# Performance work log

Measured on AMD Instinct MI355X. Metric: run time of the kernel, lower is better.

The kernel has to match this reference:

```python
"""Two layers of a bidirectional hybrid encoder trunk with parallel gated token mixers.

Each layer (sandwich-normalised sub-layers):
  h   = RMSNorm_pre(x)
  z   = h @ W_in  (one combined projection; columns split into HGRN2 q / f_fwd / f_bwd /
        i / output-gate, gMLP u|v, and the two branch merge gates)
  A   = bidirectional HGRN2 (chunkwise gated linear recurrence with 128x128 state per head)
  Bm  = chunked gMLP spatial gating unit (128-position mixing matrix per channel group)
  mix = (sigmoid(gate_a) * (A @ W_a) + sigmoid(gate_b) * (Bm @ W_b)) @ W_out
  x   = x + RMSNorm_post(mix)
  x   = x + RMSNorm_post(SwiGLU(RMSNorm_pre(x)))
  x   = x + (p[l] @ W_ple) * sigmoid(x @ W_ple_gate)
Inputs: x (BATCH, SEQ, D_MODEL), p (DEPTH, BATCH, SEQ, 256), per-layer weights stacked on a
leading DEPTH axis. Output: (BATCH, SEQ, D_MODEL).
"""
import jax, jax.numpy as jnp
from jax import lax
import numpy as np

D_MODEL = 1024
BATCH = 2
SEQ = 16384
DEPTH = 2

HG_HEADS = 8
HG_KEY_DIM = 128
HG_VAL_DIM = D_MODEL // HG_HEADS
HG_KEY = HG_HEADS * HG_KEY_DIM
HG_VAL = HG_HEADS * HG_VAL_DIM
HG_CHUNK = 64
SG_GROUPS = 8
SG_GROUP_DIM = 64
SG_WIDTH = SG_GROUPS * SG_GROUP_DIM
SG_CHUNK = 128
FFN_HIDDEN = ((8 * D_MODEL // 3 + 255) // 256) * 256
PLE_DIM = 256
EPS = 1e-6
IN_SPLITS = (HG_KEY, HG_KEY, HG_KEY, HG_VAL, HG_VAL, SG_WIDTH, SG_WIDTH, D_MODEL, D_MODEL)
N_IN = HG_KEY * 3 + HG_VAL * 2 + SG_WIDTH * 2 + D_MODEL * 2


def rms_norm(x, g):
    xf = x.astype(jnp.float32)
    y = xf * lax.rsqrt(jnp.mean(xf * xf, axis=-1, keepdims=True) + EPS)
    return (y * g.astype(jnp.float32)).astype(x.dtype)


def layer_norm(x, g, b):
    xf = x.astype(jnp.float32)
    mu = jnp.mean(xf, axis=-1, keepdims=True)
    xc = xf - mu
    y = xc * lax.rsqrt(jnp.mean(xc * xc, axis=-1, keepdims=True) + EPS)
    return (y * g.astype(jnp.float32) + b.astype(jnp.float32)).astype(x.dtype)


def layer_lower_bounds(gamma):
    sm = jax.nn.softmax(gamma.astype(jnp.float32), axis=0)
    return jnp.cumsum(sm, axis=0) - sm[0:1]


def _to_chunks(t):
    b, s, h, d = t.shape
    return t.reshape(b, s // HG_CHUNK, HG_CHUNK, h, d).transpose(1, 0, 3, 2, 4)


def hgrn2_direction(q, k, v, logf):
    """Chunkwise S_t = diag(f_t) S_{t-1} + k_t v_t^T, o_t = S_t^T q_t (forward in time).
    q, k, logf: (B, S, H, Dk) float32; v: (B, S, H, Dv). Returns (B, S, H, Dv)."""
    bsz, s, h, dk = q.shape
    dv = v.shape[-1]
    mask = jnp.tril(jnp.ones((HG_CHUNK, HG_CHUNK), dtype=jnp.float32))

    def step(state, inp):
        qc, kc, vc, gc = inp
        b = jnp.cumsum(gc, axis=2)
        o_inter = jnp.einsum('bhtk,bhkv->bhtv', qc * jnp.exp(b), state)
        diff = b[:, :, :, None, :] - b[:, :, None, :, :]
        decay = jnp.exp(jnp.minimum(diff, 0.0)) * mask[:, :, None]
        scores = jnp.einsum('bhtk,bhsk,bhtsk->bhts', qc, kc, decay)
        o_intra = jnp.einsum('bhts,bhsv->bhtv', scores, vc)
        b_last = b[:, :, -1:, :]
        new_state = (jnp.exp(b_last[:, :, 0, :])[..., None] * state
                     + jnp.einsum('bhsk,bhsv->bhkv', kc * jnp.exp(b_last - b), vc))
        return new_state, o_inter + o_intra

    init = jnp.zeros((bsz, h, dk, dv), jnp.float32)
    _, o = lax.scan(step, init, (_to_chunks(q), _to_chunks(k), _to_chunks(v), _to_chunks(logf)))
    return o.transpose(1, 0, 3, 2, 4).reshape(bsz, s, h, dv)


def hgrn2_mixer(zq, zf_fwd, zf_bwd, zi, zg, lb_f, lb_b, norm_g):
    """Bidirectional HGRN2 with separate forget gates / lower bounds per direction."""
    bsz, s, _ = zq.shape
    f32 = jnp.float32
    tiny = jnp.finfo(f32).tiny
    q = jax.nn.silu(zq.astype(f32)).reshape(bsz, s, HG_HEADS, HG_KEY_DIM)
    v = zi.astype(f32).reshape(bsz, s, HG_HEADS, HG_VAL_DIM)

    def gates(zf, lb):
        zf = zf.astype(f32)
        f = lb + (1.0 - lb) * jax.nn.sigmoid(zf)
        logf = jnp.log(jnp.maximum(f, tiny))
        k = (1.0 - lb) * jax.nn.sigmoid(-zf)
        return (k.reshape(bsz, s, HG_HEADS, HG_KEY_DIM), logf.reshape(bsz, s, HG_HEADS, HG_KEY_DIM))

    k_f, logf_f = gates(zf_fwd, lb_f)
    k_b, logf_b = gates(zf_bwd, lb_b)
    o_fwd = hgrn2_direction(q, k_f, v, logf_f)
    o_bwd = hgrn2_direction(q[:, ::-1], k_b[:, ::-1], v[:, ::-1], logf_b[:, ::-1])[:, ::-1]
    o = o_fwd + o_bwd
    o = rms_norm(o, norm_g.reshape(HG_HEADS, HG_VAL_DIM)).reshape(bsz, s, HG_VAL)
    return (o * jax.nn.silu(zg.astype(f32))).astype(zq.dtype)


def spatial_gating(zu, zv, w_s, b_s, ln_g, ln_b):
    """gMLP SGU over chunks of SG_CHUNK positions, full (bidirectional) position mixing per group."""
    bsz, s, _ = zu.shape
    u = jax.nn.gelu(zu, approximate=False)
    v = layer_norm(jax.nn.gelu(zv, approximate=False), ln_g, ln_b)
    vr = v.reshape(bsz, s // SG_CHUNK, SG_CHUNK, SG_GROUPS, SG_GROUP_DIM)
    sg = jnp.einsum('gts,bcsge->bctge', w_s, vr) + b_s.T[None, None, :, :, None]
    return u * sg.reshape(bsz, s, SG_WIDTH)


def setup_inputs(seed: int = 0) -> dict:
    key = jax.random.key(seed)
    ks = jax.random.split(key, 24)
    f32 = jnp.float32

    def nrm(k, shape, scale):
        return jax.random.normal(k, shape, f32) * scale

    def gain(k, shape):
        return 1.0 + 0.05 * jax.random.normal(k, shape, f32)

    return {
        "x": nrm(ks[0], (BATCH, SEQ, D_MODEL), 1.0),
        "p": nrm(ks[1], (DEPTH, BATCH, SEQ, PLE_DIM), 1.0),
        "norm_mix_pre": gain(ks[2], (DEPTH, D_MODEL)),
        "w_in": nrm(ks[3], (DEPTH, D_MODEL, N_IN), D_MODEL ** -0.5),
        "lb_gamma_fwd": nrm(ks[4], (DEPTH, HG_KEY), 0.1),
        "lb_gamma_bwd": nrm(ks[5], (DEPTH, HG_KEY), 0.1),
        "hg_norm": gain(ks[6], (DEPTH, HG_VAL)),
        "sg_w": nrm(ks[7], (DEPTH, SG_GROUPS, SG_CHUNK, SG_CHUNK), SG_CHUNK ** -0.5),
        "sg_b": gain(ks[8], (DEPTH, SG_GROUPS, SG_CHUNK)),
        "sg_ln_g": gain(ks[9], (DEPTH, SG_WIDTH)),
        "sg_ln_b": nrm(ks[10], (DEPTH, SG_WIDTH), 0.02),
        "w_a": nrm(ks[11], (DEPTH, HG_VAL, D_MODEL), HG_VAL ** -0.5),
        "w_b": nrm(ks[12], (DEPTH, SG_WIDTH, D_MODEL), SG_WIDTH ** -0.5),
        "w_out": nrm(ks[13], (DEPTH, D_MODEL, D_MODEL), D_MODEL ** -0.5),
        "norm_mix_post": gain(ks[14], (DEPTH, D_MODEL)),
        "norm_ffn_pre": gain(ks[15], (DEPTH, D_MODEL)),
        "w_gate": nrm(ks[16], (DEPTH, D_MODEL, FFN_HIDDEN), D_MODEL ** -0.5),
        "w_up": nrm(ks[17], (DEPTH, D_MODEL, FFN_HIDDEN), D_MODEL ** -0.5),
        "w_down": nrm(ks[18], (DEPTH, FFN_HIDDEN, D_MODEL), FFN_HIDDEN ** -0.5),
        "norm_ffn_post": gain(ks[19], (DEPTH, D_MODEL)),
        "w_ple": nrm(ks[20], (DEPTH, PLE_DIM, D_MODEL), PLE_DIM ** -0.5),
        "w_ple_gate": nrm(ks[21], (DEPTH, D_MODEL, D_MODEL), D_MODEL ** -0.5),
    }


def reference(x, p, norm_mix_pre, w_in, lb_gamma_fwd, lb_gamma_bwd, hg_norm, sg_w, sg_b,
              sg_ln_g, sg_ln_b, w_a, w_b, w_out, norm_mix_post, norm_ffn_pre, w_gate, w_up,
              w_down, norm_ffn_post, w_ple, w_ple_gate):
    lb_fwd_all = layer_lower_bounds(lb_gamma_fwd)
    lb_bwd_all = layer_lower_bounds(lb_gamma_bwd)
    offsets = [int(o) for o in np.cumsum(IN_SPLITS)[:-1]]
    for l in range(DEPTH):
        h = rms_norm(x, norm_mix_pre[l])
        z = jnp.einsum('bsd,dn->bsn', h, w_in[l])
        zq, zf_f, zf_b, zi, zg, zu, zv, ga, gb = jnp.split(z, offsets, axis=-1)
        a_out = hgrn2_mixer(zq, zf_f, zf_b, zi, zg, lb_fwd_all[l], lb_bwd_all[l], hg_norm[l])
        b_out = spatial_gating(zu, zv, sg_w[l], sg_b[l], sg_ln_g[l], sg_ln_b[l])
        merged = (jax.nn.sigmoid(ga) * jnp.einsum('bsv,vd->bsd', a_out, w_a[l])
                  + jax.nn.sigmoid(gb) * jnp.einsum('bsw,wd->bsd', b_out, w_b[l]))
        mix = jnp.einsum('bsd,de->bse', merged, w_out[l])
        x = x + rms_norm(mix, norm_mix_post[l])
        h2 = rms_norm(x, norm_ffn_pre[l])
        ff = jnp.einsum('bsf,fd->bsd',
                        jax.nn.silu(jnp.einsum('bsd,df->bsf', h2, w_gate[l]))
                        * jnp.einsum('bsd,df->bsf', h2, w_up[l]), w_down[l])
        x = x + rms_norm(ff, norm_ffn_post[l])
        x = x + (jnp.einsum('bse,ed->bsd', p[l], w_ple[l])
                 * jax.nn.sigmoid(jnp.einsum('bsd,de->bse', x, w_ple_gate[l])))
    return x
```

## Files before the change

### kernel.hip

```cpp
#include <hip/hip_runtime.h>
#include <cstdio>
#include <cstdint>
namespace pg8 {
#define PG8_LAS __attribute__((address_space(3)))
typedef unsigned short bf16_t;
typedef short bf16x8 __attribute__((ext_vector_type(8)));
typedef float f32x4 __attribute__((ext_vector_type(4)));
typedef unsigned u32x4 __attribute__((ext_vector_type(4)));
constexpr int BM = 256, BK = 64, HALF = 128, HTB = HALF * BK * 2  , STAGE_BYTES = 8 * HTB, NXCD = 8, WGM = 4;

__host__ __device__ __forceinline__ int lds_byte(int r, int c) { const int st = (r >> 4) * 2 + (c >> 5), rr = r & 15, cc = c & 31, ob = rr * 64 + cc * 2; return st * 1024 + (ob ^ (((ob >> 9) & 1) << 5)); }
__host__ __device__ __forceinline__ void stage_rc(int b, int& R, int& C) { const int st = b / 1024, sb = b % 1024, swz = sb ^ (((sb >> 9) & 1) << 5); R = (st >> 1) * 16 + swz / 64; C = (st & 1) * 32 + (swz % 64) / 2; }
__host__ __device__ __forceinline__ int perm32(int rho) { const int n = rho >> 4, i = rho & 15; return 8 * (i >> 2) + 4 * n + (i & 3); }

struct Unit { int pm, pn; };
struct Gemm { const bf16_t* A; const bf16_t* Bt; int M, N, K; };

struct StaticOrder {
    int nM, nN, nwg, G, c;
    __host__ __device__ void init(int M, int N, int G_, int c_) { nM = M / BM; nN = N / BM; nwg = nM * nN; G = G_; c = c_; }
    __host__ __device__ bool next(int i, Unit& u) const {
        const long L = (long)i * G + c; if (L >= nwg) return false;
        int wgid = (int)L; { const int q = nwg / NXCD, r = nwg % NXCD, xcd = wgid % NXCD, off = wgid / NXCD; wgid = (xcd < r ? xcd * (q + 1) : r * (q + 1) + (xcd - r) * q) + off; }
        const int nig = WGM * nN, gid = wgid / nig, fm = gid * WGM, gsz = (nM - fm) < WGM ? (nM - fm) : WGM;
// ... 239 lines not shown
#pragma unroll
        for (int ai = 0; ai < 2; ++ai)
#pragma unroll
            for (int m = 0; m < 4; ++m) {
                const int row = u.pm * 256 + ai * 128 + wr * 64 + m * 16 + fr;
#pragma unroll
                for (int bj = 0; bj < 2; ++bj) {
                    const int c = u.pn * 256 + bj * 128 + wc * 32 + 8 * fq - cbase;
                    f32x4 lo = acc[ai][bj][m][0], hi = acc[ai][bj][m][1];
                    if (KIND == 4) {
                        const f32x4 l0 = *(const f32x4*)(lb + c), l1 = *(const f32x4*)(lb + c + 4);
                        float r[8];
                        if (lb0) {
#pragma unroll
                            for (int i = 0; i < 4; ++i) {
                                r[i] = fmaxf(-__log2f(1.f + __builtin_amdgcn_exp2f(-1.44269504089f * lo[i])), -126.f);
                                r[4 + i] = fmaxf(-__log2f(1.f + __builtin_amdgcn_exp2f(-1.44269504089f * hi[i])), -126.f);
                            }
                        } else {
#pragma unroll
                        for (int i = 0; i < 4; ++i) {
                            const float f0 = l0[i] + (1.f - l0[i]) * sigm(lo[i]); r[i] = __log2f(fmaxf(f0, 1.17549435e-38f));
                            const float f1 = l1[i] + (1.f - l1[i]) * sigm(hi[i]); r[4 + i] = __log2f(fmaxf(f1, 1.17549435e-38f));
                        }
                        }
                        u32x4 v; v.x = f2h(r[0]) | (f2h(r[1]) << 16); v.y = f2h(r[2]) | (f2h(r[3]) << 16); v.z = f2h(r[4]) | (f2h(r[5]) << 16); v.w = f2h(r[6]) | (f2h(r[7]) << 16);
                        *(u32x4*)((unsigned short*)(w + dst) + (size_t)row * ld + c) = v;
                    } else {
#pragma unroll
                        for (int i = 0; i < 4; ++i) {
                            if (KIND == 1) { lo[i] = siluf(lo[i]); hi[i] = siluf(hi[i]); }
                            if (KIND == 2) { lo[i] = geluf(lo[i]); hi[i] = geluf(hi[i]); }
                            if (KIND == 3) { lo[i] = sigm(lo[i]); hi[i] = sigm(hi[i]); }
                        }
                        st8bf((bf16*)(w + dst) + (size_t)row * ld + c, lo, hi);
                    }
                }
            }
    }
    __device__ __forceinline__ void operator()(const pg8::f32x4 (&acc)[2][2][4][2], const pg8::Unit& u, int wr, int wc, int fr, int fq) const {
        { int t_ = threadIdx.x; asm volatile("" : "+v"(t_)); const int w_ = __builtin_amdgcn_readfirstlane(t_ >> 6), l_ = t_ & 63; wr = w_ >> 2; wc = w_ & 3; fr = l_ & 15; fq = l_ >> 4; }
        unsigned char* w = ws; asm volatile("" : "+s"(w));
        const int sg = u.pn >> 1;
        const float* lbt = (const float*)(w + WS_LBT);
        if (sg < 2) seg<1>(w, WS_Q, D, 0, nullptr, acc, u, wr, wc, fr, fq);
        else if (sg < 4) seg<4>(w, WS_LF, D, 1024, lbt, acc, u, wr, wc, fr, fq);
        else if (sg < 6) seg<4>(w, WS_LB, D, 2048, lbt + 1024, acc, u, wr, wc, fr, fq);
        else if (sg < 8) seg<0>(w, WS_V, D, 3072, nullptr, acc, u, wr, wc, fr, fq);
        else if (sg < 10) seg<1>(w, WS_ZG, D, 4096, nullptr, acc, u, wr, wc, fr, fq);
        else if (sg == 10) seg<2>(w, WS_U, SGWD, 5120, nullptr, acc, u, wr, wc, fr, fq);
        else if (sg == 11) seg<2>(w, WS_GV, SGWD, 5632, nullptr, acc, u, wr, wc, fr, fq);
        else if (sg < 14) seg<3>(w, WS_SA, D, 6144, nullptr, acc, u, wr, wc, fr, fq);
        else seg<3>(w, WS_SB, D, 7168, nullptr, acc, u, wr, wc, fr, fq);
    }
};
struct FG2 { unsigned char* ws;
    __device__ __forceinline__ void operator()(unsigned char* w, int row, int col, f32x4 lo, f32x4 hi) const {
        f32x4 a, b; ld8bf((const bf16*)(w + WS_SA) + (size_t)row * D + col, a, b); st8bf((bf16*)(w + WS_Q) + (size_t)row * D + col, lo * a, hi * b); } };
struct FG3 { unsigned char* ws;
    __device__ __forceinline__ void operator()(unsigned char* w, int row, int col, f32x4 lo, f32x4 hi) const {
        f32x4 a, b, c, d; ld8bf((const bf16*)(w + WS_SB) + (size_t)row * D + col, a, b); bf16* m1 = (bf16*)(w + WS_Q) + (size_t)row * D + col; ld8bf(m1, c, d); st8bf(m1, c + lo * a, d + hi * b); } };
struct FStore { unsigned char* ws; size_t off;
    __device__ __forceinline__ void operator()(unsigned char* w, int row, int col, f32x4 lo, f32x4 hi) const { st8bf((bf16*)(w + off) + (size_t)row * D + col, lo, hi); } };
struct FSig { unsigned char* ws;
    __device__ __forceinline__ void operator()(unsigned char* w, int row, int col, f32x4 lo, f32x4 hi) const {
#pragma unroll
        for (int i = 0; i < 4; ++i) { lo[i] = sigm(lo[i]); hi[i] = sigm(hi[i]); }
        st8bf((bf16*)(w + WS_MIX) + (size_t)row * D + col, lo, hi); } };
struct FG8 { unsigned char* ws; float* X;
    __device__ __forceinline__ void operator()(unsigned char* w, int row, int col, f32x4 lo, f32x4 hi) const {
        f32x4 a, b; ld8bf((const bf16*)(w + WS_MIX) + (size_t)row * D + col, a, b);
        float* xp = X + (size_t)row * D + col; const f32x4 x0 = *(const f32x4*)xp, x1 = *(const f32x4*)(xp + 4);
        *(f32x4*)xp = x0 + lo * a; *(f32x4*)(xp + 4) = x1 + hi * b; } };

template <class Epi, bool ALIGN = true> __device__ __forceinline__ void run_gemm(LAS unsigned char* lds, const bf16* A, const bf16* Bt, int M, int N, int K, const Epi& E, int tid, int bid) {
    pg8::Gemm g{A, Bt, M, N, K}; pg8::StaticOrder S; S.init(M, N, (int)gridDim.x, bid);
    pg8::gemm_phase<Epi, pg8::StaticOrder, ALIGN, true>(lds, g, S, E, tid);
}

__device__ __forceinline__ void transpose_item(const float* W, int K, int N, bf16* WT, int mode, LAS float* scr, int item, int lane) {
    const int nblk = N / 32, kb = item / nblk, nb = item % nblk, k0 = 64 * kb, n0 = 32 * nb;
    const int r0 = mode == 0 ? n0 : (256 * (n0 >> 7) + (n0 & 127) + (mode == 2 ? 128 : 0));
#pragma unroll 8
    for (int i = 0; i < 32; ++i) { const int kk = 2 * i + (lane >> 5); scr[kk * 33 + (lane & 31)] = __builtin_nontemporal_load(W + (size_t)(k0 + kk) * N + n0 + (lane & 31)); }
    asm volatile("s_waitcnt lgkmcnt(0)" ::: "memory");
    const int c = lane & 7;
#pragma unroll
    for (int j = 0; j < 4; ++j) { const int n = (lane >> 3) + 8 * j; const LAS float* s = scr + (8 * c) * 33 + n;
        u32x4 o; o.x = pk2(s[0 * 33], s[1 * 33]); o.y = pk2(s[2 * 33], s[3 * 33]); o.z = pk2(s[4 * 33], s[5 * 33]); o.w = pk2(s[6 * 33], s[7 * 33]);
        *(u32x4*)(WT + (size_t)(r0 + n) * K + k0 + 8 * c) = o; }
    asm volatile("s_waitcnt lgkmcnt(0)" ::: "memory");
}

struct Args { const float* in[22]; float* out; unsigned char* ws; int ph_lo, ph_hi; };

__device__ __forceinline__ void prologue(const __attribute__((address_space(4))) Args* a, unsigned char* ws, int l, LAS unsigned char* lds, int tid, int wave, int lane) {
    LAS float* scr = (LAS float*)(lds + wave * 16384);
    const int gw = blockIdx.x * 8 + wave, NGW = gridDim.x * 8;
    constexpr int I_IN = 16 * 256, I_A = 16 * 32, I_B = 8 * 32, I_O = 16 * 32, I_G = 16 * 88, I_D = 44 * 32, I_PG = 16 * 32, I_PL = 4 * 32;
    constexpr int NIT = I_IN + I_A + I_B + I_O + 2 * I_G + I_D + I_PG + I_PL;
    for (int it = gw; it < NIT; it += NGW) {
        int r = it;
        if (r < I_IN) { transpose_item(a->in[3] + (size_t)l * D * NIN, D, NIN, (bf16*)(ws + W_IN), 0, scr, r, lane); continue; } r -= I_IN;
        if (r < I_A) { transpose_item(a->in[11] + (size_t)l * D * D, D, D, (bf16*)(ws + W_A), 0, scr, r, lane); continue; } r -= I_A;
        if (r < I_B) { transpose_item(a->in[12] + (size_t)l * SGWD * D, SGWD, D, (bf16*)(ws + W_B), 0, scr, r, lane); continue; } r -= I_B;
        if (r < I_O) { transpose_item(a->in[13] + (size_t)l * D * D, D, D, (bf16*)(ws + W_O), 0, scr, r, lane); continue; } r -= I_O;
        if (r < I_G) { transpose_item(a->in[16] + (size_t)l * D * FF, D, FF, (bf16*)(ws + W_GU), 1, scr, r, lane); continue; } r -= I_G;
        if (r < I_G) { transpose_item(a->in[17] + (size_t)l * D * FF, D, FF, (bf16*)(ws + W_GU), 2, scr, r, lane); continue; } r -= I_G;
        if (r < I_D) { transpose_item(a->in[18] + (size_t)l * FF * D, FF, D, (bf16*)(ws + W_DN), 0, scr, r, lane); continue; } r -= I_D;
        if (r < I_PG) { transpose_item(a->in[21] + (size_t)l * D * D, D, D, (bf16*)(ws + W_PG), 0, scr, r, lane); continue; } r -= I_PG;
        transpose_item(a->in[20] + (size_t)l * PLE * D, PLE, D, (bf16*)(ws + W_PL), 0, scr, r, lane);
    }
    const int gt = blockIdx.x * 512 + tid, NGT = gridDim.x * 512;
    for (int i = gt; i < 2048; i += NGT) {
        const float* gm = a->in[i < 1024 ? 4 : 5]; const int c = i & 1023;
        ((float*)(ws + WS_LBT))[i] = (l == 0) ? 0.f : 1.f / (1.f + __expf(gm[c] - gm[1024 + c]));
    }
    for (int i = gt; i < 8 * 128 * 128 / 2; i += NGT) {
        const float* s = a->in[7] + (size_t)l * 131072 + 2 * i;
        ((unsigned*)(ws + WS_SGW))[i] = pk2(s[0], s[1]);
    }
}

__device__ __forceinline__ void ldrow8(const float* p, f32x4& a, f32x4& b) { a = *(const f32x4*)p; b = *(const f32x4*)(p + 4); }
__device__ __forceinline__ float sq8(const f32x4& a, const f32x4& b) { return (a[0] * a[0] + a[1] * a[1]) + (a[2] * a[2] + a[3] * a[3]) + (b[0] * b[0] + b[1] * b[1]) + (b[2] * b[2] + b[3] * b[3]); }
__device__ __forceinline__ void rows_r0(const float* xin, const float* g, bf16* H, int row0, int nrows, int wave, int lane) {
    const int gw = blockIdx.x * 8 + wave, NGW = gridDim.x * 8;
    f32x4 ga[2], gb[2];
#pragma unroll
    for (int j = 0; j < 2; ++j) ldrow8(g + 8 * lane + 512 * j, ga[j], gb[j]);
    for (int m = gw; m < nrows; m += NGW) {
        const float* xr = xin + (size_t)(row0 + m) * D + 8 * lane; f32x4 va[2], vb[2]; float s = 0.f;
#pragma unroll
        for (int j = 0; j < 2; ++j) { ldrow8(xr + 512 * j, va[j], vb[j]); s += sq8(va[j], vb[j]); }
        const float r = rsqrtf(wave_sum(s) * (1.f / D) + EPS);
        bf16* o = H + (size_t)m * D + 8 * lane;
#pragma unroll
        for (int j = 0; j < 2; ++j) st8bf(o + 512 * j, va[j] * r * ga[j], vb[j] * r * gb[j]);
    }
}
__device__ __forceinline__ void rows_r12(const float* xin, float* xout, const bf16* Y, const float* g1, const float* g2, bf16* Hout, const float* prow, bf16* PB, int wave, int lane) {
    const int gw = blockIdx.x * 8 + wave, NGW = gridDim.x * 8;
    for (int m = gw; m < T; m += NGW) {
        const float* xr = xin + (size_t)m * D + 8 * lane; const bf16* yr = Y + (size_t)m * D + 8 * lane;
        f32x4 va[2], vb[2], ya[2], yb[2]; float s = 0.f;
#pragma unroll
        for (int j = 0; j < 2; ++j) { ldrow8(xr + 512 * j, va[j], vb[j]); ld8bf(yr + 512 * j, ya[j], yb[j]); s += sq8(ya[j], yb[j]); }
        f32x4 pv; if (prow) pv = *(const f32x4*)(prow + (size_t)m * PLE + 4 * lane);
        const float r = rsqrtf(wave_sum(s) * (1.f / D) + EPS);
        float s2 = 0.f;
#pragma unroll
        for (int j = 0; j < 2; ++j) { f32x4 ga, gb; ldrow8(g1 + 8 * lane + 512 * j, ga, gb); va[j] = va[j] + ya[j] * r * ga; vb[j] = vb[j] + yb[j] * r * gb;
            float* xo = xout + (size_t)m * D + 8 * lane + 512 * j; *(f32x4*)xo = va[j]; *(f32x4*)(xo + 4) = vb[j];
            s2 += sq8(va[j], vb[j]); }
        bf16* o = Hout + (size_t)m * D + 8 * lane;
        if (g2) {
            const float r2 = rsqrtf(wave_sum(s2) * (1.f / D) + EPS);
#pragma unroll
            for (int j = 0; j < 2; ++j) { f32x4 ga, gb; ldrow8(g2 + 8 * lane + 512 * j, ga, gb); st8bf(o + 512 * j, va[j] * r2 * ga, vb[j] * r2 * gb); }
        } else {
#pragma unroll
            for (int j = 0; j < 2; ++j) st8bf(o + 512 * j, va[j], vb[j]);
        }
        if (prow) { u32x2 w; w.x = pk2(pv[0], pv[1]); w.y = pk2(pv[2], pv[3]); *(u32x2*)(PB + (size_t)m * PLE + 4 * lane) = w; }
    }
}

// ... 133 lines not shown
                for (int j = 0; j < 2; ++j) {
                    const int vb = 2 * (wid & 1) + j;
#pragma unroll
                    for (int i = 0; i < 16; ++i) S[j][i] *= DV[kb * 32 + rowf(i, hh)];
#pragma unroll
                    for (int kk = 0; kk < 4; ++kk) {
                        const bf16x8 a = *(const LAS bf16x8*)(lds + L_KDT + ((kb * 32 + r) * LDT + kk * 16 + 8 * hh) * 2);
                        const bf16x8 b = *(const LAS bf16x8*)(lds + L_VT + ((vb * 32 + r) * LDT + kk * 16 + 8 * hh) * 2);
                        S[j] = MFMA32(a, b, S[j]);
                    }
                }
            }
                LBAR();
            }
            f32x16 o;
            if (OUT) {
#pragma unroll
                for (int i = 0; i < 16; ++i) o[i] = 0.f;
#pragma unroll
                for (int kk = 0; kk < 8; ++kk) {
                    const bf16x8 a = *(const LAS bf16x8*)(lds + L_QD + ((otb * 32 + r) * LDQ + kk * 16 + 8 * hh) * 2);
                    const bf16x8 b = *(const LAS bf16x8*)(lds + L_ST + ((ovb * 32 + r) * LDQ + kk * 16 + 8 * hh) * 2);
                    o = MFMA32(a, b, o);
                }
#pragma unroll
                for (int kk = 0; kk < 4; ++kk) {
                    const bf16x8 a = *(const LAS bf16x8*)(lds + L_P + ((otb * 32 + r) * LDT + kk * 16 + 8 * hh) * 2);
                    const bf16x8 b = *(const LAS bf16x8*)(lds + L_VT + ((ovb * 32 + r) * LDT + kk * 16 + 8 * hh) * 2);
                    o = MFMA32(a, b, o);
                }
            }
            if (!OUT || wid < 4) {
                const int kb = wid >> 1;
#pragma unroll
                for (int j = 0; j < 2; ++j) {
                    const int vb = 2 * (wid & 1) + j;
#pragma unroll
                    for (int i = 0; i < 16; ++i) S[j][i] *= DV[kb * 32 + rowf(i, hh)];
#pragma unroll
                    for (int kk = 0; kk < 4; ++kk) {
                        const bf16x8 a = *(const LAS bf16x8*)(lds + L_KDT + ((kb * 32 + r) * LDT + kk * 16 + 8 * hh) * 2);
                        const bf16x8 b = *(const LAS bf16x8*)(lds + L_VT + ((vb * 32 + r) * LDT + kk * 16 + 8 * hh) * 2);
                        S[j] = MFMA32(a, b, S[j]);
                    }
                }
            }
            if (OUT) {
                LAS float* STG = (LAS float*)(lds + L_QS);
#pragma unroll
                for (int i = 0; i < 16; ++i) STG[(otb * 32 + rowf(i, hh)) * LDSTG + ovc] = o[i];
                LBAR();
#pragma unroll
                for (int j = 0; j < 2; ++j) {
                    const int tau = ftau + 32 * j;
                    f32x4 a = *(const LAS f32x4*)(STG + tau * LDSTG + fv0), b = *(const LAS f32x4*)(STG + tau * LDSTG + fv0 + 4);
                    if (dir == 0) {
                        st8bf(AOp + (unsigned)((tok0 + tau) * D + h * 128 + fv0), a, b);
                    } else {
                        f32x4 fa, fb, za, zb;
                        { const u32x4 w = aoraw[j];
                          fa[0] = __uint_as_float(w.x << 16); fa[1] = __uint_as_float(w.x & 0xffff0000u); fa[2] = __uint_as_float(w.y << 16); fa[3] = __uint_as_float(w.y & 0xffff0000u);
                          fb[0] = __uint_as_float(w.z << 16); fb[1] = __uint_as_float(w.z & 0xffff0000u); fb[2] = __uint_as_float(w.w << 16); fb[3] = __uint_as_float(w.w & 0xffff0000u); }
                        { const u32x4 w = zgraw[j];
                          za[0] = __uint_as_float(w.x << 16); za[1] = __uint_as_float(w.x & 0xffff0000u); za[2] = __uint_as_float(w.y << 16); za[3] = __uint_as_float(w.y & 0xffff0000u);
                          zb[0] = __uint_as_float(w.z << 16); zb[1] = __uint_as_float(w.z & 0xffff0000u); zb[2] = __uint_as_float(w.w << 16); zb[3] = __uint_as_float(w.w & 0xffff0000u); }
                        a = a + fa; b = b + fb;
                        float ss = (a[0] * a[0] + a[1] * a[1]) + (a[2] * a[2] + a[3] * a[3]) + (b[0] * b[0] + b[1] * b[1]) + (b[2] * b[2] + b[3] * b[3]);
                        ss = row16_sum(ss);
                        const float rstd = rsqrtf(ss * (1.f / 128.f) + EPS);
                        const f32x4 g0 = *(const f32x4*)(hgn_l + h * 128 + fv0), g1 = *(const f32x4*)(hgn_l + h * 128 + fv0 + 4);
                        st8bf(AOp + (unsigned)((tok0 + 63 - tau) * D + h * 128 + fv0), a * rstd * g0 * za, b * rstd * g1 * zb);
                    }
                }
            }
            LBAR();
        }
        if (!OUT) {
            const int r = lane & 31, hh = lane >> 5, kb = wid >> 1;
#pragma unroll
            for (int j = 0; j < 2; ++j) { const int vc = (2 * (wid & 1) + j) * 32 + r;
#pragma unroll
                for (int i = 0; i < 16; ++i) sp[(kb * 32 + rowf(i, hh)) * 128 + vc] = S[j][i]; }
            if (wid == 0) *(f32x2*)(DSEG + ((h * 2 + dir) * NSEG + seg) * 128 + 2 * lane) = (f32x2){__builtin_amdgcn_exp2f(dsa), __builtin_amdgcn_exp2f(dsb)};
        }
    }
}

__device__ __forceinline__ void scan_combine(unsigned char* ws, int tid) {
    float* SEG = (float*)(ws + WS_SEG); const float* DSEG = (const float*)(ws + WS_DSEG);
    const int gt = blockIdx.x * 512 + tid, NGT = gridDim.x * 512;
    for (int e = gt; e < 16 * 16384; e += NGT) {
        const int hd = e >> 14, kv = e & 16383, k = kv >> 7, dir = hd & 1;
        float* base = SEG + (size_t)hd * NSEG * 16384 + kv; const float* db = DSEG + hd * NSEG * 128 + k;
        float tv[NSEG], dv[NSEG];
#pragma unroll
        for (int st = 0; st < NSEG; ++st) { tv[st] = base[(size_t)st * 16384]; dv[st] = db[st * 128]; }
        float s = 0.f;
        if (dir == 0) {
#pragma unroll
            for (int st = 0; st < NSEG; ++st) { base[(size_t)st * 16384] = s; s = dv[st] * s + tv[st]; }
        } else {
#pragma unroll
            for (int st = NSEG - 1; st >= 0; --st) { base[(size_t)st * 16384] = s; s = dv[st] * s + tv[st]; }
        }
    }
}

__device__ __forceinline__ void sgu_item(LAS unsigned char* lds, unsigned char* ws, const float* lng, const float* lnb, const float* sgb, int item, int tid, int wid, int lane) {
    const int cidx = item >> 1, half = item & 1, tok0 = cidx * 128;
    const int r = lane & 31, hh = lane >> 5;
    const bf16* GV = (const bf16*)(ws + WS_GV); const bf16* U = (const bf16*)(ws + WS_U); bf16* BO = (bf16*)(ws + WS_BO); const bf16* SGW = (const bf16*)(ws + WS_SGW);
    constexpr int L_WS = 0, L_VN = 34816, L_MU = 52224, L_RSD = 52736, L_SG = 53248, LDSG = 68;
    LAS float* MU = (LAS float*)(lds + L_MU); LAS float* RSD = (LAS float*)(lds + L_RSD); LAS float* STG = (LAS float*)(lds + L_SG);
    const int e = tid & 63, sp = tid >> 6;
    u32x4 wsreg[4]; unsigned short gvs[16];
    {
        const int g = half * 4;
#pragma unroll
        for (int i = 0; i < 4; ++i) { const int idx = tid + 512 * i; wsreg[i] = *(const u32x4*)(SGW + (size_t)g * 16384 + (idx >> 4) * 128 + (idx & 15) * 8); }
#pragma unroll
        for (int i = 0; i < 16; ++i) gvs[i] = GV[(size_t)(tok0 + sp * 16 + i) * SGWD + g * 64 + e];
    }
    {
        u32x4 graw[16];
#pragma unroll
        for (int i = 0; i < 16; ++i) graw[i] = *(const u32x4*)(GV + (size_t)(tok0 + wid * 16 + i) * SGWD + lane * 8);
#pragma unroll
        for (int i = 0; i < 16; ++i) {
            const int s = wid * 16 + i; f32x4 a, b; { const u32x4 w = graw[i];
                a[0] = __uint_as_float(w.x << 16); a[1] = __uint_as_float(w.x & 0xffff0000u); a[2] = __uint_as_float(w.y << 16); a[3] = __uint_as_float(w.y & 0xffff0000u);
                b[0] = __uint_as_float(w.z << 16); b[1] = __uint_as_float(w.z & 0xffff0000u); b[2] = __uint_as_float(w.w << 16); b[3] = __uint_as_float(w.w & 0xffff0000u); }
            const float mean = wave_sum((a[0] + a[1]) + (a[2] + a[3]) + (b[0] + b[1]) + (b[2] + b[3])) * (1.f / SGWD);
            a = a - mean; b = b - mean;
            const float var = wave_sum((a[0] * a[0] + a[1] * a[1]) + (a[2] * a[2] + a[3] * a[3]) + (b[0] * b[0] + b[1] * b[1]) + (b[2] * b[2] + b[3] * b[3])) * (1.f / SGWD);
            if (lane == 0) { MU[s] = mean; RSD[s] = rsqrtf(var + EPS); }
        }
    }
    LBAR();
    for (int gi = 0; gi < 4; ++gi) {
        const int g = half * 4 + gi;
#pragma unroll
        for (int i = 0; i < 4; ++i) { const int idx = tid + 512 * i; *(LAS u32x4*)(lds + L_WS + ((idx >> 4) * LDQ + (idx & 15) * 8) * 2) = wsreg[i]; }
        {
            const float gg = lng[g * 64 + e], bb = lnb[g * 64 + e];
            unsigned pkd[8];
#pragma unroll
            for (int i = 0; i < 8; ++i) { const int s = sp * 16 + 2 * i;
                pkd[i] = pk2((bf2f(gvs[2 * i]) - MU[s]) * RSD[s] * gg + bb, (bf2f(gvs[2 * i + 1]) - MU[s + 1]) * RSD[s + 1] * gg + bb); }
            LAS u32x4* vp = (LAS u32x4*)(lds + L_VN + (e * LDQ + sp * 16) * 2);
            vp[0] = (u32x4){pkd[0], pkd[1], pkd[2], pkd[3]}; vp[1] = (u32x4){pkd[4], pkd[5], pkd[6], pkd[7]};
        }
        const int et = tid >> 3, eg8 = 8 * (tid & 7);
        u32x4 ureg[2];
#pragma unroll
        for (int j = 0; j < 2; ++j) ureg[j] = *(const u32x4*)(U + (size_t)(tok0 + et + 64 * j) * SGWD + g * 64 + eg8);
        if (gi + 1 < 4) {
#pragma unroll
            for (int i = 0; i < 4; ++i) { const int idx = tid + 512 * i; wsreg[i] = *(const u32x4*)(SGW + (size_t)(g + 1) * 16384 + (idx >> 4) * 128 + (idx & 15) * 8); }
#pragma unroll
            for (int i = 0; i < 16; ++i) gvs[i] = GV[(size_t)(tok0 + sp * 16 + i) * SGWD + (g + 1) * 64 + e];
        }
        LBAR();
        const int tb = wid >> 1, eb = wid & 1;
        f32x16 acc;
#pragma unroll
        for (int i = 0; i < 16; ++i) acc[i] = 0.f;
// ... 176 lines not shown
                            for (int n = 0; n < 2; ++n) pre[m2][bj][n] = *(const f32x4*)(xin + off2 + bj * 128 + n * 4); }
                } }
        st2.run(acc, u, wr, wc, fr, fq, lds, wid, lane);
#pragma unroll
        for (int ai = 0; ai < 2; ++ai)
#pragma unroll
            for (int m = 0; m < 4; ++m) { const int r = ai * 128 + wr * 64 + m * 16 + fr; const float s2 = S[r]; const size_t off = (size_t)(b * TB + u.pm * 256 + r) * D + col0;
#pragma unroll
                for (int bj = 0; bj < 2; ++bj) { const f32x4 x0 = acc[ai][bj][m][0], x1 = acc[ai][bj][m][1];
                    *(f32x4*)(xout + off + bj * 128) = x0; *(f32x4*)(xout + off + bj * 128 + 4) = x1;
                    const f32x4 h0 = *(const f32x4*)(g2 + col0 + bj * 128), h1 = *(const f32x4*)(g2 + col0 + bj * 128 + 4);
                    st8bf(H2o + off + bj * 128, x0 * s2 * h0, x1 * s2 * h1); }
                asm volatile("" ::: "memory"); }
    }
};
struct EpiG6Fused {
    static constexpr bool PERM = true, AFTER_DRAIN = true; static constexpr int MID = 0;
    int l, b;
    __device__ __forceinline__ void fused(pg8::f32x4 (&acc)[2][2][4][2], const pg8::Unit& u, int wr, int wc, int fr, int fq, LAS unsigned char* lds, int wid, int lane) const {
        KArgs ka = (KArgs)__builtin_amdgcn_kernarg_segment_ptr(); asm volatile("" : "+s"(ka));
        unsigned char* ws = ka->ws;
        float* X = ka->out; const float* g3 = ka->in[19] + l * D;
        bf16* H2o = (bf16*)(ws + WS_H2);
        const RowStat st{(float*)(ws + WS_XB), (unsigned*)(ws + WS_CNT) + (size_t)(8 + l * 2 + b) * 4096};
        const LAS float* S = (const LAS float*)(lds + 8192);
        const int col0 = u.pn * 256 + wc * 32 + 8 * fq;
        f32x4 pre[4][2][2];
#pragma unroll
        for (int m = 0; m < 4; ++m) { const size_t off = (size_t)(b * TB + u.pm * 256 + wr * 64 + m * 16 + fr) * D + col0;
#pragma unroll
            for (int bj = 0; bj < 2; ++bj)
#pragma unroll
                for (int n = 0; n < 2; ++n) pre[m][bj][n] = *(const f32x4*)(X + off + bj * 128 + n * 4); }
        st.run(acc, u, wr, wc, fr, fq, lds, wid, lane);
#pragma unroll
        for (int ai = 0; ai < 2; ++ai)
#pragma unroll
            for (int m = 0; m < 4; ++m) { const int r = ai * 128 + wr * 64 + m * 16 + fr; const float s3 = S[r]; const size_t off = (size_t)(b * TB + u.pm * 256 + r) * D + col0;
#pragma unroll
                for (int bj = 0; bj < 2; ++bj) {
                    const f32x4 b0 = pre[m][bj][0], b1 = pre[m][bj][1];
                    const f32x4 h0 = *(const f32x4*)(g3 + col0 + bj * 128), h1 = *(const f32x4*)(g3 + col0 + bj * 128 + 4);
                    const f32x4 x0 = b0 + acc[ai][bj][m][0] * s3 * h0, x1 = b1 + acc[ai][bj][m][1] * s3 * h1;
                    *(f32x4*)(X + off + bj * 128) = x0; *(f32x4*)(X + off + bj * 128 + 4) = x1;
                    st8bf(H2o + off + bj * 128, x0, x1); }
                if (ai == 0 && m == 3) {
                    asm volatile("" ::: "memory");
#pragma unroll
                    for (int m2 = 0; m2 < 4; ++m2) { const size_t off2 = (size_t)(b * TB + u.pm * 256 + 128 + wr * 64 + m2 * 16 + fr) * D + col0;
#pragma unroll
                        for (int bj = 0; bj < 2; ++bj)
#pragma unroll
                            for (int n = 0; n < 2; ++n) pre[m2][bj][n] = *(const f32x4*)(X + off2 + bj * 128 + n * 4); }
                } }
    }
};
constexpr int PH_PER_LAYER = 18, N_PHASES = 2 * PH_PER_LAYER;
#ifndef PROBE_MASK
#define PROBE_MASK 0
#endif
__global__ void __launch_bounds__(512, 2) mega(Args a) {
    extern __shared__ __attribute__((aligned(16))) unsigned char lds_raw[];
    LAS unsigned char* lds = (LAS unsigned char*)lds_raw;
    if (threadIdx.x < 4) ((LAS unsigned*)(lds + LDS_ST))[threadIdx.x] = 0u;
    __syncthreads();
    (void)xcd_barrier_post((unsigned*)(a.ws + WS_BAR), (volatile LAS unsigned*)(lds + LDS_ST));
    int rep = 0;
    for (int st = a.ph_lo; ; ) {
        int tid = threadIdx.x; asm volatile("" : "+v"(tid));
        KArgs ka = (KArgs)__builtin_amdgcn_kernarg_segment_ptr(); asm volatile("" : "+s"(ka));
        unsigned char* ws = ka->ws; float* X = ka->out;
        int bid = blockIdx.x; asm volatile("" : "+s"(bid));
        const int lane = tid & 63, wave = __builtin_amdgcn_readfirstlane(tid >> 6);
        const int l = st / PH_PER_LAYER, idx = st % PH_PER_LAYER;
        const float* xin = l == 0 ? ka->in[0] : X;
        const bool fusedR1 = (gridDim.x == 256);
        if (fusedR1 && idx == 13) { ++st; continue; }
        const int kind = idx == 0 ? 0 : (idx <= 12 ? 1 + (idx - 1) % 6 : idx - 6);
        if (idx == 0) {
            prologue(ka, ws, l, lds, tid, wave, lane);
            rows_r0(xin, ka->in[2] + l * D, (bf16*)(ws + WS_H), 0, TB, wave, lane);
            if (fusedR1) {
                const float* pr = ka->in[1] + (size_t)l * T * PLE; bf16* pb = (bf16*)(ws + WS_PB2);
                for (size_t i = (size_t)bid * 512 + tid; i < (size_t)T * PLE / 8; i += (size_t)gridDim.x * 512) { const f32x4 a = __builtin_nontemporal_load((const f32x4*)(pr + 8 * i)), b = __builtin_nontemporal_load((const f32x4*)(pr + 8 * i + 4)); st8bf(pb + 8 * i, a, b); }
            }
        } else if (idx <= 12) {
            const int b = (idx - 1) / 6, sub = (idx - 1) % 6;
            if (sub == 0) {
                EpiG1 E{ws, l == 0 ? 1 : 0};
                run_gemm(lds, (const bf16*)(ws + WS_H), (const bf16*)(ws + W_IN), TB, NIN, D, E, tid, bid);
            } else if (sub == 1) {
                for (int it = bid; it < 8 * NSEG; it += gridDim.x) scan_item<false>(lds, ws, ka->in[6] + l * D, it, tid, wave, lane);
                for (int it = bid; it < 128 * 2; it += gridDim.x) sgu_item(lds, ws, ka->in[9] + l * SGWD, ka->in[10] + l * SGWD, ka->in[8] + l * 1024, it, tid, wave, lane);
                if (b == 0) rows_r0(xin, ka->in[2] + l * D, (bf16*)(ws + WS_H), TB, TB, wave, lane);
            } else if (sub == 2) {
                scan_combine(ws, tid);
            } else if (sub == 3) {
                for (int it = bid; it < 8 * NSEG; it += gridDim.x) scan_item<true>(lds, ws, ka->in[6] + l * D, it, tid, wave, lane);
            } else if (sub == 4) {
                { EpiRow8<FG2> E{FG2{ws}};
                  run_gemm(lds, (const bf16*)(ws + WS_AO), (const bf16*)(ws + W_A), TB, D, D, E, tid, bid); }
                { int tid2 = threadIdx.x; asm volatile("" : "+v"(tid2)); KArgs ka2 = (KArgs)__builtin_amdgcn_kernarg_segment_ptr(); asm volatile("" : "+s"(ka2)); unsigned char* ws2 = ka2->ws; int bid2 = blockIdx.x; asm volatile("" : "+s"(bid2));
                  EpiRow8<FG3> E{FG3{ws2}};
                  run_gemm(lds, (const bf16*)(ws2 + WS_BO), (const bf16*)(ws2 + W_B), TB, D, SGWD, E, tid2, bid2); }
            } else if (fusedR1) {
                EpiG4Fused E{l, b};
                run_gemm<EpiG4Fused, false>(lds, (const bf16*)(ws + WS_Q), (const bf16*)(ws + W_O), TB, D, D, E, tid, bid);
            } else {
                EpiRow8<FStore> E{FStore{ws, WS_MIX + (size_t)b * TB * D * 2}};
                run_gemm(lds, (const bf16*)(ws + WS_Q), (const bf16*)(ws + W_O), TB, D, D, E, tid, bid);
            }
        } else if (idx == 13) {
            rows_r12(xin, X, (const bf16*)(ws + WS_MIX), ka->in[14] + l * D, ka->in[15] + l * D, (bf16*)(ws + WS_H2), nullptr, nullptr, wave, lane);
        } else if (idx == 14) {
            EpiSwiglu E{ws};
            run_gemm(lds, (const bf16*)(ws + (fusedR1 ? WS_MIX : WS_H2)), (const bf16*)(ws + W_GU), T, 2 * FF, D, E, tid, bid);
        } else if (fusedR1 && (idx == 15 || idx == 16)) {
            const int b = idx - 15;
            EpiG6Fused E{l, b};
            run_gemm<EpiG6Fused, false>(lds, (const bf16*)(ws + WS_HID) + (size_t)b * TB * FF, (const bf16*)(ws + W_DN), TB, D, FF, E, tid, bid);
        } else if (idx == 15) {
            EpiRow8<FStore> E{FStore{ws, WS_MIX}};
            run_gemm(lds, (const bf16*)(ws + WS_HID), (const bf16*)(ws + W_DN), T, D, FF, E, tid, bid);
        } else if (idx == 16) {
            rows_r12(X, X, (const bf16*)(ws + WS_MIX), ka->in[19] + l * D, nullptr, (bf16*)(ws + WS_H2), ka->in[1] + (size_t)l * T * PLE, (bf16*)(ws + WS_PB), wave, lane);
        } else {
            { EpiRow8<FSig> E{FSig{ws}};
              run_gemm(lds, (const bf16*)(ws + WS_H2), (const bf16*)(ws + W_PG), T, D, D, E, tid, bid); }
            { int tid2 = threadIdx.x; asm volatile("" : "+v"(tid2)); KArgs ka2 = (KArgs)__builtin_amdgcn_kernarg_segment_ptr(); asm volatile("" : "+s"(ka2)); unsigned char* ws2 = ka2->ws; int bid2 = blockIdx.x; asm volatile("" : "+s"(bid2));
              EpiRow8<FG8> E{FG8{ws2, ka2->out}};
              run_gemm(lds, (const bf16*)(ws2 + (gridDim.x == 256 ? WS_PB2 : WS_PB)), (const bf16*)(ws2 + W_PL), T, D, PLE, E, tid2, bid2); }
        }
        if (PROBE_MASK != 0 && rep == 0 && ((PROBE_MASK >> kind) & 1)) { rep = 1; __syncthreads(); continue; }
        rep = 0;
        if (st + 1 >= ka->ph_hi) break;
        if (ka->ph_lo < 0) cg::this_grid().sync();
        else { XcdBarrier xb; xb.bar = (unsigned*)(ka->ws + WS_BAR); xb.x = xb_xcc_id(); xb.st = (volatile LAS unsigned*)(lds + LDS_ST); xcd_barrier(xb); }
        ++st;
    }
}

extern "C" void kernel_launch(void* const* d_in, const int* in_sizes, int n_in, void* d_out, int out_size, void* d_ws, size_t ws_size, hipStream_t stream) {
    static int grid = 0;
    if (grid == 0) {
        if (n_in != 22 || ws_size < WS_END) { fprintf(stderr, "kernel_launch: unexpected n_in %d / ws_size %zu (need %zu)\n", n_in, ws_size, (size_t)WS_END); grid = -1; return; }
        int dev = 0, cus = 0, per_cu = 0;
        hipGetDevice(&dev); hipDeviceGetAttribute(&cus, hipDeviceAttributeMultiprocessorCount, dev);
        hipFuncSetAttribute((const void*)mega, hipFuncAttributeMaxDynamicSharedMemorySize, LDS_BYTES);
        hipOccupancyMaxActiveBlocksPerMultiprocessor(&per_cu, (const void*)mega, 512, LDS_BYTES);
        if (per_cu < 1) per_cu = 1;
        (void)hipGetLastError();
        grid = cus * per_cu;
    }
    if (grid < 0) return;
    if (hipMemsetAsync((char*)d_ws + WS_BAR, 0, CTL_ZERO_BYTES, stream) != hipSuccess) { fprintf(stderr, "memset failed\n"); return; }
    Args a{};
    for (int i = 0; i < 22; ++i) a.in[i] = (const float*)d_in[i];
    a.out = (float*)d_out; a.ws = (unsigned char*)d_ws; a.ph_lo = 0; a.ph_hi = N_PHASES;
    void* args[] = {&a};
    hipError_t e = hipLaunchCooperativeKernel((const void*)mega, dim3(grid), dim3(512), args, LDS_BYTES, stream);
    if (e != hipSuccess) fprintf(stderr, "cooperative launch failed: %s (grid %d)\n", hipGetErrorString(e), grid);
}
```

Measured before the change: 3.953 ms.

## Add dedicated fused bidirectional scan pass-1 item sharing V loads and prefetch

Replaces the generic scan_item<false> in the first scan phase with a specialised scan_p1_item. It computes the forward and backward segment states in one pass, sharing the V tile and the MFMA B operand between them. It also prefetches the next chunk's gate and value rows into registers while the current chunk runs. Separately, it drops the nontemporal-load hints in the weight transpose and the PLE conversion. The new path raises register pressure and LDS use in exchange for fewer redundant loads, and the cache-hint change may alter L2 behaviour.

```diff
diff --git a/kernel.hip b/kernel.hip
--- a/kernel.hip
+++ b/kernel.hip
@@ -345,7 +345,7 @@
     const int nblk = N / 32, kb = item / nblk, nb = item % nblk, k0 = 64 * kb, n0 = 32 * nb;
     const int r0 = mode == 0 ? n0 : (256 * (n0 >> 7) + (n0 & 127) + (mode == 2 ? 128 : 0));
 #pragma unroll 8
-    for (int i = 0; i < 32; ++i) { const int kk = 2 * i + (lane >> 5); scr[kk * 33 + (lane & 31)] = __builtin_nontemporal_load(W + (size_t)(k0 + kk) * N + n0 + (lane & 31)); }
+    for (int i = 0; i < 32; ++i) { const int kk = 2 * i + (lane >> 5); scr[kk * 33 + (lane & 31)] = W[(size_t)(k0 + kk) * N + n0 + (lane & 31)]; }
     asm volatile("s_waitcnt lgkmcnt(0)" ::: "memory");
     const int c = lane & 7;
 #pragma unroll
@@ -645,6 +645,109 @@
 #pragma unroll
                 for (int i = 0; i < 16; ++i) sp[(kb * 32 + rowf(i, hh)) * 128 + vc] = S[j][i]; }
             if (wid == 0) *(f32x2*)(DSEG + ((h * 2 + dir) * NSEG + seg) * 128 + 2 * lane) = (f32x2){__builtin_amdgcn_exp2f(dsa), __builtin_amdgcn_exp2f(dsb)};
+        }
+    }
+}
+
+__device__ __forceinline__ void scan_p1_item(LAS unsigned char* lds, unsigned char* ws, int item, int tid_in, int wid, int lane_in) {
+    const int h = item / NSEG, seg = item % NSEG;
+    float* SEG = (float*)(ws + WS_SEG); float* DSEG = (float*)(ws + WS_DSEG);
+    const unsigned short* LFp = (const unsigned short*)(ws + WS_LF); const unsigned short* LBp = (const unsigned short*)(ws + WS_LB); const bf16* Vp = (const bf16*)(ws + WS_V);
+    constexpr int P_KF = 0, P_KB = 18432, P_VT = 36864, P_TOT = 55296, P_DV = 63488;
+    LAS float* TOT = (LAS float*)(lds + P_TOT); LAS float* DV = (LAS float*)(lds + P_DV);
+    int tid = tid_in, lane = lane_in;
+    asm volatile("" : "+v"(tid), "+v"(lane));
+    f32x16 Sf[2], Sb[2];
+#pragma unroll
+    for (int j = 0; j < 2; ++j)
+#pragma unroll
+        for (int i = 0; i < 16; ++i) { Sf[j][i] = 0.f; Sb[j][i] = 0.f; }
+    float dsfa = 0.f, dsfb = 0.f, pba = 0.f, pbb = 0.f;
+    unsigned lraw[8], braw[8], vraw[8];
+    {
+        const unsigned e0 = (unsigned)(((seg * SEGCH) * 64 + wid * 8) * D + h * 128 + 2 * lane);
+#pragma unroll
+        for (int i = 0; i < 8; ++i) lraw[i] = *(const unsigned*)(LFp + (e0 + (unsigned)(i * D)));
+#pragma unroll
+        for (int i = 0; i < 8; ++i) braw[i] = *(const unsigned*)(LBp + (e0 + (unsigned)(i * D)));
+#pragma unroll
+        for (int i = 0; i < 8; ++i) vraw[i] = *(const unsigned*)(Vp + (e0 + (unsigned)(i * D)));
+    }
+    for (int ci = 0; ci < SEGCH; ++ci) {
+        asm volatile("" : "+v"(tid), "+v"(lane));
+        const int r = lane & 31, hh = lane >> 5;
+        float blfa[8], blfb[8], lfa[8], lfb[8], blba[8], blbb[8], lba[8], lbb[8]; float rfa = 0.f, rfb = 0.f, rba = 0.f, rbb = 0.f;
+#pragma unroll
+        for (int i = 0; i < 8; ++i) {
+            lfa[i] = h2f((unsigned short)(lraw[i] & 0xffffu)); lfb[i] = h2f((unsigned short)(lraw[i] >> 16)); rfa += lfa[i]; rfb += lfb[i]; blfa[i] = rfa; blfb[i] = rfb;
+            lba[i] = h2f((unsigned short)(braw[i] & 0xffffu)); lbb[i] = h2f((unsigned short)(braw[i] >> 16)); blba[i] = rba; blbb[i] = rbb; rba += lba[i]; rbb += lbb[i];
+        }
+        *(LAS f32x2*)(TOT + wid * 128 + 2 * lane) = (f32x2){rfa, rfb};
+        *(LAS f32x2*)(TOT + (8 + wid) * 128 + 2 * lane) = (f32x2){rba, rbb};
+        LBAR();
+        float offa = 0.f, offb = 0.f, bta = 0.f, btb = 0.f, oba = 0.f, obb = 0.f, tba = 0.f, tbb = 0.f;
+#pragma unroll
+        for (int p = 0; p < 8; ++p) { const f32x2 t = *(const LAS f32x2*)(TOT + p * 128 + 2 * lane), u = *(const LAS f32x2*)(TOT + (8 + p) * 128 + 2 * lane);
+            if (p < wid) { offa += t[0]; offb += t[1]; oba += u[0]; obb += u[1]; } bta += t[0]; btb += t[1]; tba += u[0]; tbb += u[1]; }
+        float kfa[8], kfb[8], kba[8], kbb[8];
+#pragma unroll
+        for (int i = 0; i < 8; ++i) {
+            kfa[i] = (1.f - __builtin_amdgcn_exp2f(lfa[i])) * __builtin_amdgcn_exp2f(bta - (blfa[i] + offa));
+            kfb[i] = (1.f - __builtin_amdgcn_exp2f(lfb[i])) * __builtin_amdgcn_exp2f(btb - (blfb[i] + offb));
+            kba[i] = (1.f - __builtin_amdgcn_exp2f(lba[i])) * __builtin_amdgcn_exp2f(pba + oba + blba[i]);
+            kbb[i] = (1.f - __builtin_amdgcn_exp2f(lbb[i])) * __builtin_amdgcn_exp2f(pbb + obb + blbb[i]);
+        }
+        {
+            LAS u32x4* kf = (LAS u32x4*)(lds + P_KF + ((2 * lane) * LDT + wid * 8) * 2); LAS u32x4* kb_ = (LAS u32x4*)(lds + P_KB + ((2 * lane) * LDT + wid * 8) * 2); LAS u32x4* vp = (LAS u32x4*)(lds + P_VT + ((2 * lane) * LDT + wid * 8) * 2);
+            kf[0] = (u32x4){pk2(kfa[0], kfa[1]), pk2(kfa[2], kfa[3]), pk2(kfa[4], kfa[5]), pk2(kfa[6], kfa[7])};
+            kf[LDT * 2 / 16] = (u32x4){pk2(kfb[0], kfb[1]), pk2(kfb[2], kfb[3]), pk2(kfb[4], kfb[5]), pk2(kfb[6], kfb[7])};
+            kb_[0] = (u32x4){pk2(kba[0], kba[1]), pk2(kba[2], kba[3]), pk2(kba[4], kba[5]), pk2(kba[6], kba[7])};
+            kb_[LDT * 2 / 16] = (u32x4){pk2(kbb[0], kbb[1]), pk2(kbb[2], kbb[3]), pk2(kbb[4], kbb[5]), pk2(kbb[6], kbb[7])};
+            u32x4 va, vb;
+#pragma unroll
+            for (int j = 0; j < 4; ++j) { va[j] = (vraw[2 * j] & 0xffffu) | (vraw[2 * j + 1] << 16); vb[j] = (vraw[2 * j] >> 16) | (vraw[2 * j + 1] & 0xffff0000u); }
+            vp[0] = va; vp[LDT * 2 / 16] = vb;
+        }
+        if (wid == 0) { *(LAS f32x2*)(DV + 2 * lane) = (f32x2){__builtin_amdgcn_exp2f(bta), __builtin_amdgcn_exp2f(btb)}; dsfa += bta; dsfb += btb; }
+        pba += tba; pbb += tbb;
+        if (ci + 1 < SEGCH) {
+            const unsigned e0 = (unsigned)(((seg * SEGCH + ci + 1) * 64 + wid * 8) * D + h * 128 + 2 * lane);
+#pragma unroll
+            for (int i = 0; i < 8; ++i) lraw[i] = *(const unsigned*)(LFp + (e0 + (unsigned)(i * D)));
+#pragma unroll
+            for (int i = 0; i < 8; ++i) braw[i] = *(const unsigned*)(LBp + (e0 + (unsigned)(i * D)));
+#pragma unroll
+            for (int i = 0; i < 8; ++i) vraw[i] = *(const unsigned*)(Vp + (e0 + (unsigned)(i * D)));
+        }
+        LBAR();
+        {
+            const int kb = wid >> 1;
+#pragma unroll
+            for (int j = 0; j < 2; ++j) {
+                const int vb = 2 * (wid & 1) + j;
+#pragma unroll
+                for (int i = 0; i < 16; ++i) Sf[j][i] *= DV[kb * 32 + rowf(i, hh)];
+#pragma unroll
+                for (int kk = 0; kk < 4; ++kk) {
+                    const bf16x8 b = *(const LAS bf16x8*)(lds + P_VT + ((vb * 32 + r) * LDT + kk * 16 + 8 * hh) * 2);
+                    const bf16x8 af = *(const LAS bf16x8*)(lds + P_KF + ((kb * 32 + r) * LDT + kk * 16 + 8 * hh) * 2);
+                    const bf16x8 ab = *(const LAS bf16x8*)(lds + P_KB + ((kb * 32 + r) * LDT + kk * 16 + 8 * hh) * 2);
+                    Sf[j] = MFMA32(af, b, Sf[j]); Sb[j] = MFMA32(ab, b, Sb[j]);
+                }
+            }
+        }
+        LBAR();
+    }
+    {
+        const int r = lane & 31, hh = lane >> 5, kb = wid >> 1;
+        float* spf = SEG + (size_t)((h * 2 + 0) * NSEG + seg) * 16384; float* spb = SEG + (size_t)((h * 2 + 1) * NSEG + seg) * 16384;
+#pragma unroll
+        for (int j = 0; j < 2; ++j) { const int vc = (2 * (wid & 1) + j) * 32 + r;
+#pragma unroll
+            for (int i = 0; i < 16; ++i) { spf[(kb * 32 + rowf(i, hh)) * 128 + vc] = Sf[j][i]; spb[(kb * 32 + rowf(i, hh)) * 128 + vc] = Sb[j][i]; } }
+        if (wid == 0) {
+            *(f32x2*)(DSEG + ((h * 2 + 0) * NSEG + seg) * 128 + 2 * lane) = (f32x2){__builtin_amdgcn_exp2f(dsfa), __builtin_amdgcn_exp2f(dsfb)};
+            *(f32x2*)(DSEG + ((h * 2 + 1) * NSEG + seg) * 128 + 2 * lane) = (f32x2){__builtin_amdgcn_exp2f(pba), __builtin_amdgcn_exp2f(pbb)};
         }
     }
 }
@@ -987,7 +1090,7 @@
             rows_r0(xin, ka->in[2] + l * D, (bf16*)(ws + WS_H), 0, TB, wave, lane);
             if (fusedR1) {
                 const float* pr = ka->in[1] + (size_t)l * T * PLE; bf16* pb = (bf16*)(ws + WS_PB2);
-                for (size_t i = (size_t)bid * 512 + tid; i < (size_t)T * PLE / 8; i += (size_t)gridDim.x * 512) { const f32x4 a = __builtin_nontemporal_load((const f32x4*)(pr + 8 * i)), b = __builtin_nontemporal_load((const f32x4*)(pr + 8 * i + 4)); st8bf(pb + 8 * i, a, b); }
+                for (size_t i = (size_t)bid * 512 + tid; i < (size_t)T * PLE / 8; i += (size_t)gridDim.x * 512) { f32x4 a, b; ldrow8(pr + 8 * i, a, b); st8bf(pb + 8 * i, a, b); }
             }
         } else if (idx <= 12) {
             const int b = (idx - 1) / 6, sub = (idx - 1) % 6;
@@ -995,7 +1098,7 @@
                 EpiG1 E{ws, l == 0 ? 1 : 0};
                 run_gemm(lds, (const bf16*)(ws + WS_H), (const bf16*)(ws + W_IN), TB, NIN, D, E, tid, bid);
             } else if (sub == 1) {
-                for (int it = bid; it < 8 * NSEG; it += gridDim.x) scan_item<false>(lds, ws, ka->in[6] + l * D, it, tid, wave, lane);
+                for (int it = bid; it < 8 * NSEG; it += gridDim.x) scan_p1_item(lds, ws, it, tid, wave, lane);
                 for (int it = bid; it < 128 * 2; it += gridDim.x) sgu_item(lds, ws, ka->in[9] + l * SGWD, ka->in[10] + l * SGWD, ka->in[8] + l * 1024, it, tid, wave, lane);
                 if (b == 0) rows_r0(xin, ka->in[2] + l * D, (bf16*)(ws + WS_H), TB, TB, wave, lane);
             } else if (sub == 2) {
```

New measurement: 3.967 ms (median of 2 runs). Within noise of the previous version (+0.4%).
